# Performance work log

Measured on AMD Instinct MI355X. Metric: run time of the kernel, lower is better.

## Reference

```python
"""Interleaved hybrid decoder trunk: four pre-norm residual layers; layer i uses token mixer (i mod 4) and every layer ends with a gated ConvFFN.
Mixers: 0 multi-scale causal pooling (PoolFormer), 1 diagonal complex SSM (S5), 2 RG-LRU recurrent block (Hawk/Griffin), 3 stick-breaking attention with QK-norm.
Input x: (BATCH, SEQ, D_MODEL) float32. Output: (BATCH, SEQ, D_MODEL).
"""
import math
import jax, jax.numpy as jnp
from jax import lax

D_MODEL = 1024
BATCH = 16
SEQ = 2048
DEPTH = 4

N_MIXERS = 4
EPS = 1e-6
POOL_WINDOWS = (2, 4, 8, 16)
POOL_GROUP = D_MODEL // len(POOL_WINDOWS)
S5_GROUP = 16
S5_GROUPS = D_MODEL // S5_GROUP
S5_STATE = 64
S5_DT_MIN = 1e-3
S5_DT_MAX = 1e-1
LRU_WIDTH = D_MODEL
LRU_BLOCKS = 4
LRU_BLOCK = LRU_WIDTH // LRU_BLOCKS
LRU_CONV = 4
LRU_C = 8.0
SB_HEADS = 16
SB_HEAD_DIM = D_MODEL // SB_HEADS
SB_Q_BLOCK = 128
FFN_HIDDEN = 2816
FFN_CONV = 3


def n_layers_of(m):
    return len(range(m, DEPTH, N_MIXERS))


def rms_norm(x, g):
    xf = x.astype(jnp.float32)
    y = xf * lax.rsqrt(jnp.mean(xf * xf, axis=-1, keepdims=True) + EPS)
    return (y * g.astype(jnp.float32)).astype(x.dtype)


def causal_depthwise_conv(x, w, b):
    k_width = w.shape[0]
    seq = x.shape[1]
    xp = jnp.pad(x, ((0, 0), (k_width - 1, 0), (0, 0)))
    y = b
    for k in range(k_width):
        y = y + w[k] * xp[:, k:k + seq]
    return y


def linear_scan_combine(left, right):
    a_l, b_l = left
    a_r, b_r = right
    return a_r * a_l, a_r * b_l + b_r


def pool_mixer(x, w, b, scale):
    bsz, seq, _ = x.shape
    xf = x.astype(jnp.float32)
    cs = jnp.pad(jnp.cumsum(xf, axis=1), ((0, 0), (1, 0), (0, 0)))
    pos = jnp.arange(seq)
    groups = []
    for gi, w_len in enumerate(POOL_WINDOWS):
        c = cs[..., gi * POOL_GROUP:(gi + 1) * POOL_GROUP]
        lo = jnp.maximum(pos + 1 - w_len, 0)
        window_sum = c[:, 1:] - jnp.take(c, lo, axis=1)
        count = (pos + 1 - lo).astype(jnp.float32)[:, None]
        groups.append(window_sum / count - xf[..., gi * POOL_GROUP:(gi + 1) * POOL_GROUP])
    d = jnp.stack(groups, axis=2)
    y = jnp.einsum('bsgc,gcd->bsgd', d, w.astype(jnp.float32)).reshape(bsz, seq, D_MODEL) + b
    return (scale * y).astype(x.dtype)


def s5_mixer(x, lam_re, lam_im, log_dt, b_re, b_im, c_re, c_im, d_skip, w_out, b_out):
    f32 = jnp.float32
    bsz, seq, _ = x.shape
    xf = x.astype(f32)
    u = xf.reshape(bsz, seq, S5_GROUPS, S5_GROUP)
    lam = lax.complex(jnp.minimum(lam_re.astype(f32), -1e-4), lam_im.astype(f32))
    dt = jnp.exp(log_dt.astype(f32))[:, None]
    lam_bar = jnp.exp(lam * dt)
    b_bar = ((lam_bar - 1.0) / lam)[..., None] * lax.complex(b_re.astype(f32), b_im.astype(f32))
    bu = lax.complex(jnp.einsum('bsgh,gph->bsgp', u, jnp.real(b_bar)),
                     jnp.einsum('bsgh,gph->bsgp', u, jnp.imag(b_bar)))
    a = jnp.broadcast_to(lam_bar, (seq,) + lam_bar.shape)[None]
    _, states = lax.associative_scan(linear_scan_combine, (a, bu), axis=1)
    y = (jnp.einsum('bsgp,ghp->bsgh', jnp.real(states), c_re.astype(f32))
         - jnp.einsum('bsgp,ghp->bsgh', jnp.imag(states), c_im.astype(f32)))
    y = y.reshape(bsz, seq, D_MODEL) + d_skip.astype(f32) * xf
    y = jax.nn.gelu(y).astype(x.dtype)
    val, gate = jnp.split(y @ w_out + b_out, 2, axis=-1)
    return val * jax.nn.sigmoid(gate)


def rglru_mixer(x, w_in, conv_w, conv_b, w_a, b_a, w_x, b_x, lam, w_out):
    f32 = jnp.float32
    bsz, seq, _ = x.shape
    gate_branch, rec = jnp.split(x @ w_in, 2, axis=-1)
    rec = causal_depthwise_conv(rec, conv_w, conv_b).astype(f32)
    rb = rec.reshape(bsz, seq, LRU_BLOCKS, LRU_BLOCK)
    r = jax.nn.sigmoid(jnp.einsum('bsnc,ncd->bsnd', rb, w_a.astype(f32)).reshape(bsz, seq, LRU_WIDTH) + b_a)
    i = jax.nn.sigmoid(jnp.einsum('bsnc,ncd->bsnd', rb, w_x.astype(f32)).reshape(bsz, seq, LRU_WIDTH) + b_x)
    log_a = -LRU_C * r * jax.nn.softplus(-lam.astype(f32))
    a = jnp.exp(log_a)
    mult = jnp.sqrt(-jnp.expm1(2.0 * log_a))
    _, h = lax.associative_scan(linear_scan_combine, (a, mult * (i * rec)), axis=1)
    y = jax.nn.gelu(gate_branch.astype(f32)) * h
    return y.astype(x.dtype) @ w_out


def stick_breaking_mixer(x, w_qkv, q_g, k_g, w_o):
    bsz, seq, _ = x.shape
    q, k, v = jnp.split(x @ w_qkv, 3, axis=-1)
    to_heads = lambda t: t.reshape(bsz, seq, SB_HEADS, SB_HEAD_DIM).transpose(0, 2, 1, 3)
    q = rms_norm(to_heads(q), q_g)
    k = rms_norm(to_heads(k), k_g)
    v = to_heads(v)
    scale = 1.0 / math.sqrt(SB_HEAD_DIM)
    outs = []
    for start in range(0, seq, SB_Q_BLOCK):
        end = start + SB_Q_BLOCK
        kb, vb = k[:, :, :end], v[:, :, :end]
        z = jnp.einsum('bhtd,bhsd->bhts', q[:, :, start:end], kb).astype(jnp.float32) * scale
        t_pos = start + jnp.arange(SB_Q_BLOCK)[:, None]
        s_pos = jnp.arange(end)[None, :]
        mask = s_pos < t_pos
        log_1m_beta = jnp.where(mask, jax.nn.log_sigmoid(-z), 0.0)
        rest = lax.cumsum(log_1m_beta, axis=3, reverse=True) - log_1m_beta
        att = jnp.where(mask, jnp.exp(jax.nn.log_sigmoid(z) + rest), 0.0)
        outs.append(jnp.einsum('bhts,bhsd->bhtd', att.astype(v.dtype), vb))
    o = jnp.concatenate(outs, axis=2).transpose(0, 2, 1, 3).reshape(bsz, seq, D_MODEL)
    return o @ w_o


def conv_ffn(x, w_in, conv_w, conv_b, w_out):
    h = causal_depthwise_conv(x @ w_in, conv_w, conv_b)
    val, gate = jnp.split(h, 2, axis=-1)
    return (jax.nn.silu(gate) * val) @ w_out


def setup_inputs(seed: int = 0) -> dict:
    key = jax.random.key(seed)
    ks = iter(jax.random.split(key, 40))
    nrm = lambda shape, std: jax.random.normal(next(ks), shape, jnp.float32) * std
    gain = lambda shape: 1.0 + nrm(shape, 0.02)
    nA, nB, nC, nD = (n_layers_of(m) for m in range(N_MIXERS))
    G, P, H = S5_GROUPS, S5_STATE, S5_GROUP
    a0 = jax.random.uniform(next(ks), (nC, LRU_WIDTH), jnp.float32, 0.9, 0.999)
    return {
        "x": nrm((BATCH, SEQ, D_MODEL), 1.0),
        "norm_mix_g": gain((DEPTH, D_MODEL)),
        "norm_ffn_g": gain((DEPTH, D_MODEL)),
        "pool_w": nrm((nA, len(POOL_WINDOWS), POOL_GROUP, POOL_GROUP), POOL_GROUP ** -0.5),
        "pool_b": nrm((nA, D_MODEL), 0.01),
        "pool_scale": 1.0 + nrm((nA, D_MODEL), 0.1),
        "s5_lam_re": -0.5 + nrm((nA * 0 + nB, G, P), 0.01),
        "s5_lam_im": math.pi * jnp.arange(P, dtype=jnp.float32) + nrm((nB, G, P), 0.01),
        "s5_log_dt": jax.random.uniform(next(ks), (nB, G), jnp.float32, math.log(S5_DT_MIN), math.log(S5_DT_MAX)),
        "s5_b_re": nrm((nB, G, P, H), (2 * H) ** -0.5),
        "s5_b_im": nrm((nB, G, P, H), (2 * H) ** -0.5),
        "s5_c_re": nrm((nB, G, H, P), P ** -0.5),
        "s5_c_im": nrm((nB, G, H, P), P ** -0.5),
        "s5_d": nrm((nB, D_MODEL), 1.0),
        "s5_w_out": nrm((nB, D_MODEL, 2 * D_MODEL), D_MODEL ** -0.5),
        "s5_b_out": nrm((nB, 2 * D_MODEL), 0.01),
        "lru_w_in": nrm((nC, D_MODEL, 2 * LRU_WIDTH), D_MODEL ** -0.5),
        "lru_conv_w": nrm((nC, LRU_CONV, LRU_WIDTH), LRU_CONV ** -0.5),
        "lru_conv_b": nrm((nC, LRU_WIDTH), 0.01),
        "lru_w_a": nrm((nC, LRU_BLOCKS, LRU_BLOCK, LRU_BLOCK), LRU_BLOCK ** -0.5),
        "lru_b_a": nrm((nC, LRU_WIDTH), 0.01),
        "lru_w_x": nrm((nC, LRU_BLOCKS, LRU_BLOCK, LRU_BLOCK), LRU_BLOCK ** -0.5),
        "lru_b_x": nrm((nC, LRU_WIDTH), 0.01),
        "lru_lam": jnp.log(a0) - jnp.log1p(-a0),
        "lru_w_out": nrm((nC, LRU_WIDTH, D_MODEL), LRU_WIDTH ** -0.5),
        "sb_w_qkv": nrm((nD, D_MODEL, 3 * D_MODEL), D_MODEL ** -0.5),
        "sb_q_g": gain((nD, SB_HEAD_DIM)),
        "sb_k_g": gain((nD, SB_HEAD_DIM)),
        "sb_w_o": nrm((nD, D_MODEL, D_MODEL), D_MODEL ** -0.5),
        "ffn_w_in": nrm((DEPTH, D_MODEL, 2 * FFN_HIDDEN), D_MODEL ** -0.5),
        "ffn_conv_w": nrm((DEPTH, FFN_CONV, 2 * FFN_HIDDEN), FFN_CONV ** -0.5),
        "ffn_conv_b": nrm((DEPTH, 2 * FFN_HIDDEN), 0.01),
        "ffn_w_out": nrm((DEPTH, FFN_HIDDEN, D_MODEL), FFN_HIDDEN ** -0.5),
    }


def reference(x, norm_mix_g, norm_ffn_g,
              pool_w, pool_b, pool_scale,
              s5_lam_re, s5_lam_im, s5_log_dt, s5_b_re, s5_b_im, s5_c_re, s5_c_im, s5_d, s5_w_out, s5_b_out,
              lru_w_in, lru_conv_w, lru_conv_b, lru_w_a, lru_b_a, lru_w_x, lru_b_x, lru_lam, lru_w_out,
              sb_w_qkv, sb_q_g, sb_k_g, sb_w_o,
              ffn_w_in, ffn_conv_w, ffn_conv_b, ffn_w_out):
    for layer in range(DEPTH):
        m, j = layer % N_MIXERS, layer // N_MIXERS
        h = rms_norm(x, norm_mix_g[layer])
        if m == 0:
            y = pool_mixer(h, pool_w[j], pool_b[j], pool_scale[j])
        elif m == 1:
            y = s5_mixer(h, s5_lam_re[j], s5_lam_im[j], s5_log_dt[j], s5_b_re[j], s5_b_im[j],
                         s5_c_re[j], s5_c_im[j], s5_d[j], s5_w_out[j], s5_b_out[j])
        elif m == 2:
            y = rglru_mixer(h, lru_w_in[j], lru_conv_w[j], lru_conv_b[j], lru_w_a[j], lru_b_a[j],
                            lru_w_x[j], lru_b_x[j], lru_lam[j], lru_w_out[j])
        else:
            y = stick_breaking_mixer(h, sb_w_qkv[j], sb_q_g[j], sb_k_g[j], sb_w_o[j])
        x = x + y.astype(x.dtype)
        f = conv_ffn(rms_norm(x, norm_ffn_g[layer]), ffn_w_in[layer], ffn_conv_w[layer], ffn_conv_b[layer], ffn_w_out[layer])
        x = x + f.astype(x.dtype)
    return x
```

## Files before the change

### kernel.hip

```cpp
#include <hip/hip_runtime.h>
#include <hip/hip_cooperative_groups.h>
#include <cstdio>
#include <cstring>
namespace cg = cooperative_groups;

#define LAS __attribute__((address_space(3)))
typedef unsigned short bf16_t;
typedef short bf16x8 __attribute__((ext_vector_type(8)));
typedef short bf16x4 __attribute__((ext_vector_type(4)));
typedef float f32x4 __attribute__((ext_vector_type(4)));
typedef float f32x16 __attribute__((ext_vector_type(16)));
typedef unsigned u32x4 __attribute__((ext_vector_type(4)));
typedef unsigned u32x2 __attribute__((ext_vector_type(2)));

constexpr int T = 32768, D = 1024, SEQ = 2048, FH = 2816, F2 = 5632;
constexpr int NTHREADS = 512;
constexpr int LDS_BYTES = 147456;
constexpr int XCH_OFF = 131072, MISC_OFF = 131072 + 8192;
constexpr size_t MiB = 1u << 20;
constexpr size_t WS_WPOOL = 1 * MiB, WS_WS5 = 2 * MiB, WS_WLIN = 6 * MiB, WS_WGATE = 10 * MiB, WS_WLOUT = 11 * MiB,
                 WS_WQKV = 13 * MiB, WS_WWO = 19 * MiB, WS_WF1 = 21 * MiB, WS_WF2 = 65 * MiB,
                 WS_HN = 96 * MiB, WS_BIG = 160 * MiB, WS_RAW = 480 * MiB, WS_END = 492 * MiB;
constexpr size_t ACT = 64 * MiB;

typedef __bf16 bf16v2_t __attribute__((ext_vector_type(2)));
__device__ __forceinline__ unsigned cvt_pk_bf16(float lo, float hi) { const bf16v2_t v = {(__bf16)lo, (__bf16)hi}; return __builtin_bit_cast(unsigned, v); }
__device__ __forceinline__ float bf2f(unsigned short b) { return __uint_as_float(((unsigned)b) << 16); }
__device__ __forceinline__ float bflo(unsigned w) { return __uint_as_float(w << 16); }
__device__ __forceinline__ float bfhi(unsigned w) { return __uint_as_float(w & 0xffff0000u); }
__device__ __forceinline__ float sigmoidf_(float x) { return __builtin_amdgcn_rcpf(1.0f + __expf(-x)); }
__device__ __forceinline__ float gelu_tanh(float x) { const float k = 1.5957691216f * (x + 0.044715f * x * x * x); return x * __builtin_amdgcn_rcpf(1.0f + __expf(-k)); }
__device__ __forceinline__ float wave_sum(float v) {
#pragma unroll
    for (int o = 1; o < 64; o <<= 1) v += __shfl_xor(v, o);
    return v;
}
__device__ __forceinline__ int otid() { int t = threadIdx.x; asm volatile("" : "+v"(t)); return t; }
template <int CTRL> __device__ __forceinline__ float dpp_upd(float old, float src) {
    return __int_as_float(__builtin_amdgcn_update_dpp(__float_as_int(old), __float_as_int(src), CTRL, 0xf, 0xf, false));
}
template <int CTRL> __device__ __forceinline__ float dpp0(float src) { return __int_as_float(__builtin_amdgcn_update_dpp(0, __float_as_int(src), CTRL, 0xf, 0xf, true)); }
__device__ __forceinline__ float prev1(float prev, float cur) { const float t = dpp_upd<0x121>(0.f, prev); return dpp_upd<0x111>(t, cur); }
__device__ __forceinline__ float prev2(float prev, float cur) { const float t = dpp_upd<0x122>(0.f, prev); return dpp_upd<0x112>(t, cur); }

namespace pg8 {
constexpr int BM = 256, BK = 64, HALF = 128, HTB = HALF * BK * 2, STAGE_BYTES = 8 * HTB, NXCD = 8, WGM = 8;
__host__ __device__ __forceinline__ int lds_byte(int r, int c) { const int st = (r >> 4) * 2 + (c >> 5), rr = r & 15, cc = c & 31, ob = rr * 64 + cc * 2; return st * 1024 + (ob ^ (((ob >> 9) & 1) << 5)); }
__host__ __device__ __forceinline__ void stage_rc(int b, int& R, int& C) { const int st = b / 1024, sb = b % 1024, swz = sb ^ (((sb >> 9) & 1) << 5); R = (st >> 1) * 16 + swz / 64; C = (st & 1) * 32 + (swz % 64) / 2; }
__host__ __device__ __forceinline__ int perm32(int rho) { const int n = rho >> 4, i = rho & 15; return 8 * (i >> 2) + 4 * n + (i & 3); }
struct Unit { int pm, pn; };
struct Gemm { const bf16_t* A; const bf16_t* Bt; int M, N, K, lda, ldb, a_shift, a_step; };
struct StaticOrder {
    int nM, nN, nwg, G, c;
    __device__ __forceinline__ void init(int M, int N, int G_, int c_) { nM = M / BM; nN = N / BM; nwg = nM * nN; G = G_; c = c_; }
    __device__ __forceinline__ bool next(int i, Unit& u) const {
// ... 135 lines not shown
#pragma unroll
                    for (int bj = 0; bj < 2; ++bj)
#pragma unroll
                        for (int n = 0; n < 2; ++n) *(f32x4*)(out + (size_t)(row0 + ai * 128 + (2 * mh + m) * 16) * D + col0 + bj * 128 + n * 16) = bs[m][bj][n] + sv[bj][n] * (acc[ai][bj][2 * mh + m][n] + bv[bj][n]);
                asm volatile("" ::: "memory"); }
    }
};
struct EpiGateRes {
    static constexpr bool PERM = true, ROWPERM = false;
    float* x; const float* bias;
    __device__ __forceinline__ void operator()(AccRef acc, const Unit& u, int wr, int wc, int fr, int fq) const {
        const int row0 = u.pm * 256 + wr * 64 + fr, col0 = u.pn * 128 + wc * 32 + 8 * fq;
        f32x4 bv[2], bg[2];
#pragma unroll
        for (int n = 0; n < 2; ++n) { bv[n] = *(const f32x4*)(bias + col0 + 4 * n); bg[n] = *(const f32x4*)(bias + D + col0 + 4 * n); }
#pragma unroll
        for (int ai = 0; ai < 2; ++ai) {
            f32x4 xs[4][2];
#pragma unroll
            for (int m = 0; m < 4; ++m)
#pragma unroll
                for (int n = 0; n < 2; ++n) xs[m][n] = *(const f32x4*)(x + (size_t)(row0 + ai * 128 + m * 16) * D + col0 + 4 * n);
#pragma unroll
            for (int m = 0; m < 4; ++m)
#pragma unroll
                for (int n = 0; n < 2; ++n) { f32x4 xv = xs[m][n]; const f32x4 v = acc[ai][0][m][n] + bv[n], gt = acc[ai][1][m][n] + bg[n];
#pragma unroll
                    for (int j = 0; j < 4; ++j) xv[j] += v[j] * sigmoidf_(gt[j]);
                    *(f32x4*)(x + (size_t)(row0 + ai * 128 + m * 16) * D + col0 + 4 * n) = xv; }
            asm volatile("" ::: "memory"); }
    }
};
struct EpiLruIn {
    static constexpr bool PERM = true, ROWPERM = false;
    bf16_t* GG; bf16_t* RP;
    __device__ __forceinline__ void operator()(AccRef acc, const Unit& u, int wr, int wc, int fr, int fq) const {
        const int row0 = u.pm * 256 + wr * 64 + fr; const bool isg = u.pn < 4;
        bf16_t* dst = isg ? GG : RP; const int col0 = (u.pn & 3) * 256 + wc * 32 + 8 * fq;
#pragma unroll
        for (int ai = 0; ai < 2; ++ai)
#pragma unroll
            for (int m = 0; m < 4; ++m) { bf16_t* rp = dst + (size_t)(row0 + ai * 128 + m * 16) * D + col0;
#pragma unroll
                for (int bj = 0; bj < 2; ++bj) { f32x4 v0 = acc[ai][bj][m][0], v1 = acc[ai][bj][m][1];
                    if (isg) {
#pragma unroll
                        for (int j = 0; j < 4; ++j) { v0[j] = gelu_tanh(v0[j]); v1[j] = gelu_tanh(v1[j]); } }
                    u32x4 w; w.x = cvt_pk_bf16(v0[0], v0[1]); w.y = cvt_pk_bf16(v0[2], v0[3]); w.z = cvt_pk_bf16(v1[0], v1[1]); w.w = cvt_pk_bf16(v1[2], v1[3]);
                    *(u32x4*)(rp + bj * 128) = w; } }
    }
};
struct EpiGates {
    static constexpr bool PERM = true, ROWPERM = false;
    const bf16_t* REC; bf16_t* LA; bf16_t* BV; const float* b_a; const float* b_x; const float* lam;
    __device__ __forceinline__ void operator()(AccRef acc, const Unit& u, int wr, int wc, int fr, int fq) const {
        const int row0 = u.pm * 256 + wr * 64 + fr, col0 = u.pn * 128 + wc * 32 + 8 * fq;
        u32x4 rws[2][4];
#pragma unroll
        for (int ai = 0; ai < 2; ++ai)
#pragma unroll
            for (int m = 0; m < 4; ++m) rws[ai][m] = *(const u32x4*)(REC + (size_t)(row0 + ai * 128 + m * 16) * D + col0);
#pragma unroll
        for (int n = 0; n < 2; ++n) {
            const f32x4 ba = *(const f32x4*)(b_a + col0 + 4 * n), bx = *(const f32x4*)(b_x + col0 + 4 * n), l = *(const f32x4*)(lam + col0 + 4 * n);
            f32x4 k8;
#pragma unroll
            for (int j = 0; j < 4; ++j) k8[j] = -8.0f * __logf(1.0f + __expf(-l[j]));
#pragma unroll
            for (int ai = 0; ai < 2; ++ai)
#pragma unroll
                for (int m = 0; m < 4; ++m) { const size_t off = (size_t)(row0 + ai * 128 + m * 16) * D + col0 + 4 * n;
                    float lo[4], bo[4];
#pragma unroll
                    for (int j = 0; j < 4; ++j) { const unsigned w = rws[ai][m][2 * n + (j >> 1)]; const float rec = (j & 1) ? bfhi(w) : bflo(w);
                        const float r = sigmoidf_(acc[ai][0][m][n][j] + ba[j]), ig = sigmoidf_(acc[ai][1][m][n][j] + bx[j]);
                        const float la = k8[j] * r; const float mult = __builtin_sqrtf(1.0f - __expf(2.0f * la));
                        lo[j] = la; bo[j] = mult * ig * rec; }
                    *(u32x2*)(LA + off) = (u32x2){cvt_pk_bf16(lo[0], lo[1]), cvt_pk_bf16(lo[2], lo[3])}; *(u32x2*)(BV + off) = (u32x2){cvt_pk_bf16(bo[0], bo[1]), cvt_pk_bf16(bo[2], bo[3])}; }
        }
    }
};
struct EpiQKV {
// ... 126 lines not shown
__device__ __forceinline__ void xcd_barrier(const XcdBarrier& b) {
    asm volatile("s_waitcnt vmcnt(0) lgkmcnt(0)" ::: "memory");
    __syncthreads();
    if (threadIdx.x == 0) {
        unsigned* bar = b.bar;
        __builtin_amdgcn_s_waitcnt(0);
        unsigned nloc = b.st[0], nx = b.st[1];
        if (nloc == 0u) { xcd_barrier_complete(bar, b.x, nloc, nx); b.st[0] = nloc; b.st[1] = nx; }
        const unsigned old = xb_add(&bar[XB_XSUB(b.x)], 1u);
        const unsigned gen = old / nloc;
        if (old + 1u == (gen + 1u) * nloc) {
            __builtin_amdgcn_fence(__ATOMIC_RELEASE, "agent");
            asm volatile("s_waitcnt vmcnt(0)" ::: "memory");
            const unsigned og = xb_add(&bar[XB_TOP], 1u);
            const unsigned tg = og / nx;
            if (og + 1u == (tg + 1u) * nx) xb_add(&bar[XB_TOPGEN], 1u);
            else XB_SPIN(xb_ld(&bar[XB_TOPGEN]) == tg, bar);
            __builtin_amdgcn_fence(__ATOMIC_ACQUIRE, "agent");
            xb_add(&bar[XB_XGEN(b.x)], 1u);
            asm volatile("s_waitcnt vmcnt(0)" ::: "memory");
        } else {
            XB_SPIN(xb_ld(&bar[XB_XGEN(b.x)]) == gen, bar);
            __builtin_amdgcn_fence(__ATOMIC_ACQUIRE, "agent");
            asm volatile("s_waitcnt vmcnt(0)" ::: "memory");
        }
    }
    __syncthreads();
}

struct Job { const float* src; bf16_t* dst; int K, ld, nrows, map, hh, item0; };
constexpr int NJOBS = 33;
struct Params {
    const float* in[33]; float* out; unsigned char* ws;
    Job jobs[NJOBS]; int nitems; int pad;
};

__device__ __forceinline__ int map_col(int map, int hh, int j) {
    if (map == 0) return j;
    if (map == 1) { const int pn = j >> 8, bj = (j >> 7) & 1, i = j & 127; return bj * hh + 128 * pn + i; }
    const int pn = j >> 8, cl = j & 255, bj = cl >> 7, h4 = (cl & 127) >> 5, i = cl & 31; return 256 * pn + 64 * h4 + 32 * bj + i;
}

__device__ __forceinline__ void weights_phase(const Params& P, LAS unsigned char* lds) {
    const int tid__ = otid(); const int lane = tid__ & 63, wave = tid__ >> 6;
    LAS float* scr = (LAS float*)(lds + wave * 8448);
    const int gw = blockIdx.x * 8 + wave, ngw = gridDim.x * 8;
    for (int it = gw; it < P.nitems; it += ngw) {
        int ji = 0;
#pragma unroll 1
        for (int q = 1; q < NJOBS; ++q) if (it >= P.jobs[q].item0) ji = q;
        const Job jb = P.jobs[ji];
        const int r = it - jb.item0, nblk = jb.nrows / 32, kb = r / nblk, nb = r % nblk, k0 = 64 * kb, n0 = 32 * nb, c0 = map_col(jb.map, jb.hh, n0);
#pragma unroll 8
        for (int i = 0; i < 32; ++i) { const int kk = 2 * i + (lane >> 5); scr[kk * 33 + (lane & 31)] = jb.src[(size_t)(k0 + kk) * jb.ld + c0 + (lane & 31)]; }
        asm volatile("s_waitcnt lgkmcnt(0)" ::: "memory");
        const int c = lane & 7;
#pragma unroll
        for (int j = 0; j < 4; ++j) { const int n = (lane >> 3) + 8 * j; const LAS float* s = scr + (8 * c) * 33 + n;
            u32x4 o; o.x = cvt_pk_bf16(s[0 * 33], s[1 * 33]); o.y = cvt_pk_bf16(s[2 * 33], s[3 * 33]); o.z = cvt_pk_bf16(s[4 * 33], s[5 * 33]); o.w = cvt_pk_bf16(s[6 * 33], s[7 * 33]);
            *(u32x4*)(jb.dst + (size_t)(n0 + n) * jb.K + k0 + 8 * c) = o; }
        asm volatile("s_waitcnt lgkmcnt(0)" ::: "memory");
    }
}
__device__ __forceinline__ void rmsnorm_phase(const float* x, const float* g, bf16_t* hn) {
    const int tid__ = otid(); const int lane = tid__ & 63, wave = tid__ >> 6;
    const int gw = blockIdx.x * 8 + wave, ngw = gridDim.x * 8;
    f32x4 gv[4];
#pragma unroll
    for (int j = 0; j < 4; ++j) gv[j] = *((const f32x4*)g + lane + 64 * j);
    f32x4 v[4];
    if (gw < T) {
#pragma unroll
        for (int j = 0; j < 4; ++j) v[j] = ((const f32x4*)(x + (size_t)gw * D) + lane)[64 * j]; }
    for (int m = gw; m < T; m += ngw) {
        f32x4 vn[4];
        const int mn = (m + ngw < T) ? m + ngw : m;
#pragma unroll
        for (int j = 0; j < 4; ++j) vn[j] = ((const f32x4*)(x + (size_t)mn * D) + lane)[64 * j];
        float s = 0.f;
#pragma unroll
// ... 10 lines not shown
    const u32x4 w = *(const u32x4*)p;
#pragma unroll
    for (int i = 0; i < 4; ++i) { v[2 * i] = bflo(w[i]); v[2 * i + 1] = bfhi(w[i]); }
}
__device__ __forceinline__ void st8(bf16_t* p, const float (&v)[8]) {
    u32x4 w; w.x = cvt_pk_bf16(v[0], v[1]); w.y = cvt_pk_bf16(v[2], v[3]); w.z = cvt_pk_bf16(v[4], v[5]); w.w = cvt_pk_bf16(v[6], v[7]);
    *(u32x4*)p = w;
}
__device__ __forceinline__ void pool_phase(const bf16_t* hn, bf16_t* dd) {
    for (int gid = blockIdx.x * NTHREADS + otid(); gid < (T / 32) * 128; gid += gridDim.x * NTHREADS) {
        const int col8 = gid & 127, chunk = gid >> 7, w = 2 << (col8 >> 5), t0 = chunk * 32, pos0 = t0 & (SEQ - 1);
        const bf16_t* hp = hn + (size_t)t0 * D + col8 * 8; bf16_t* dp = dd + (size_t)t0 * D + col8 * 8;
        float s[8];
#pragma unroll
        for (int i = 0; i < 8; ++i) s[i] = 0.f;
        if (pos0) for (int k = 1; k <= w; ++k) { float v[8]; ld8(hp - (size_t)k * D, v);
#pragma unroll
            for (int i = 0; i < 8; ++i) s[i] += v[i]; }
        for (int i = 0; i < 32; ++i) {
            float cur[8]; ld8(hp + (size_t)i * D, cur); const int pos = pos0 + i;
#pragma unroll
            for (int q = 0; q < 8; ++q) s[q] += cur[q];
            if (pos >= w) { float v[8]; ld8(hp + (size_t)(i - w) * D, v);
#pragma unroll
                for (int q = 0; q < 8; ++q) s[q] -= v[q]; }
            const float inv = 1.0f / (float)(pos + 1 < w ? pos + 1 : w);
            float o[8];
#pragma unroll
            for (int q = 0; q < 8; ++q) o[q] = s[q] * inv - cur[q];
            st8(dp + (size_t)i * D, o);
        }
    }
}
__device__ __forceinline__ void lruconv_phase(const bf16_t* pre, const float* cw, const float* cb, bf16_t* rec) {
    for (int gid = blockIdx.x * NTHREADS + otid(); gid < (T / 32) * 128; gid += gridDim.x * NTHREADS) {
        const int col8 = gid & 127, chunk = gid >> 7, t0 = chunk * 32, pos0 = t0 & (SEQ - 1);
        const bf16_t* hp = pre + (size_t)t0 * D + col8 * 8; bf16_t* dp = rec + (size_t)t0 * D + col8 * 8;
        float w0[8], w1[8], w2[8], w3[8], bb[8], p3[8], p2[8], p1[8];
#pragma unroll
        for (int i = 0; i < 8; ++i) { w0[i] = cw[col8 * 8 + i]; w1[i] = cw[D + col8 * 8 + i]; w2[i] = cw[2 * D + col8 * 8 + i]; w3[i] = cw[3 * D + col8 * 8 + i]; bb[i] = cb[col8 * 8 + i]; p3[i] = 0.f; p2[i] = 0.f; p1[i] = 0.f; }
        if (pos0) { ld8(hp - 3 * (size_t)D, p3); ld8(hp - 2 * (size_t)D, p2); ld8(hp - (size_t)D, p1); }
        for (int i = 0; i < 32; ++i) {
            float cur[8], o[8]; ld8(hp + (size_t)i * D, cur);
#pragma unroll
            for (int q = 0; q < 8; ++q) { o[q] = bb[q] + w0[q] * p3[q] + w1[q] * p2[q] + w2[q] * p1[q] + w3[q] * cur[q]; p3[q] = p2[q]; p2[q] = p1[q]; p1[q] = cur[q]; }
            st8(dp + (size_t)i * D, o);
        }
    }
}
__device__ __forceinline__ void lruscan_phase(const bf16_t* LA, const bf16_t* BV, bf16_t* GG, LAS unsigned char* lds) {
    LAS float* sA = (LAS float*)lds; LAS float* sB = sA + 64 * 64;
    const int tid__ = otid(); const int c8 = tid__ & 7, tc = tid__ >> 3;
    for (int unit = blockIdx.x; unit < 256; unit += gridDim.x) {
        const int b = unit >> 4, cgp = unit & 15;
        const size_t base = ((size_t)b * SEQ + tc * 32) * D + cgp * 64 + c8 * 8;
        float sl[8], Bv[8], h[8];
#pragma unroll
        for (int q = 0; q < 8; ++q) { sl[q] = 0.f; Bv[q] = 0.f; h[q] = 0.f; }
#pragma unroll 4
        for (int i = 0; i < 32; ++i) { float la[8], bb[8]; ld8(LA + base + (size_t)i * D, la); ld8(BV + base + (size_t)i * D, bb);
#pragma unroll
            for (int q = 0; q < 8; ++q) { Bv[q] = __expf(la[q]) * Bv[q] + bb[q]; sl[q] += la[q]; } }
#pragma unroll
        for (int q = 0; q < 8; ++q) { sA[tc * 64 + c8 * 8 + q] = __expf(sl[q]); sB[tc * 64 + c8 * 8 + q] = Bv[q]; }
        __syncthreads();
        for (int j = 0; j < tc; ++j) {
            const f32x4 a0 = *(const LAS f32x4*)(sA + j * 64 + c8 * 8), a1 = *(const LAS f32x4*)(sA + j * 64 + c8 * 8 + 4), b0 = *(const LAS f32x4*)(sB + j * 64 + c8 * 8), b1 = *(const LAS f32x4*)(sB + j * 64 + c8 * 8 + 4);
#pragma unroll
            for (int q = 0; q < 4; ++q) { h[q] = a0[q] * h[q] + b0[q]; h[4 + q] = a1[q] * h[4 + q] + b1[q]; } }
#pragma unroll 4
        for (int i = 0; i < 32; ++i) { float la[8], bb[8], gg[8], y[8]; ld8(LA + base + (size_t)i * D, la); ld8(BV + base + (size_t)i * D, bb); ld8(GG + base + (size_t)i * D, gg);
#pragma unroll
            for (int q = 0; q < 8; ++q) { h[q] = __expf(la[q]) * h[q] + bb[q]; y[q] = gg[q] * h[q]; }
            st8(GG + base + (size_t)i * D, y); }
        __syncthreads();
    }
}
__device__ __forceinline__ void ffn_fix_panel(const float* raw, const float* cw, const float* cb, bf16_t* Aout, int pm) {
    if ((pm & 7) == 0) return;
    const int tid = otid();
    float x0[11][2], x1[11][2], x2[11][2], w0[11][2], w1[11][2], w2[11][2], bb[11][2];
#pragma unroll
    for (int k = 0; k < 11; ++k) {
        const int idx = tid + k * NTHREADS, hc = idx % FH, rr = idx / FH, pn = hc >> 7, cl = hc & 127;
        const float* cur = raw + (size_t)(pm * 22 + pn) * 1024; const float* prv = raw + (size_t)((pm - 1) * 22 + pn) * 1024;
#pragma unroll
        for (int part = 0; part < 2; ++part) { const int off = part * 128 + cl, col = part * FH + hc;
            x0[k][part] = cur[rr * 256 + off]; x1[k][part] = rr ? cur[off] : prv[3 * 256 + off]; x2[k][part] = rr ? prv[3 * 256 + off] : prv[2 * 256 + off];
            bb[k][part] = cb[col]; w2[k][part] = cw[2 * F2 + col]; w1[k][part] = cw[F2 + col]; w0[k][part] = cw[col]; }
    }
#pragma unroll
    for (int k = 0; k < 11; ++k) {
        const int idx = tid + k * NTHREADS, hc = idx % FH, rr = idx / FH;
        const float hv = bb[k][0] + w2[k][0] * x0[k][0] + w1[k][0] * x1[k][0] + w0[k][0] * x2[k][0];
        const float hg = bb[k][1] + w2[k][1] * x0[k][1] + w1[k][1] * x1[k][1] + w0[k][1] * x2[k][1];
        const float o = hg * sigmoidf_(hg) * hv;
        Aout[(size_t)(pm * 256 + rr) * FH + hc] = (bf16_t)(cvt_pk_bf16(o, 0.f) & 0xffffu);
    }
}

__device__ __forceinline__ void s5_phase(const Params& P, const bf16_t* hn, bf16_t* ys, LAS unsigned char* lds) {
    const int tid__ = otid(); const int lane = tid__ & 63, wave = tid__ >> 6;
    if (wave >= 4) return;
    LAS unsigned* S = (LAS unsigned*)(lds + wave * 8704);
    const float* lam_re = P.in[6]; const float* lam_im = P.in[7]; const float* log_dt = P.in[8]; const float* b_re = P.in[9]; const float* b_im = P.in[10];
    const float* c_re = P.in[11]; const float* c_im = P.in[12]; const float* dsk = P.in[13];
    const int c32 = lane & 31, hf = lane >> 5, c16 = lane & 15, q4 = lane >> 4;
    for (int unit = blockIdx.x * 4 + wave; unit < 1024; unit += gridDim.x * 4) {
        const int b = unit >> 6, g = unit & 63;
        const float dt = expf(log_dt[g]);
        float ar, ai;
        { const float lr = fminf(lam_re[g * 64 + lane], -1e-4f), li = lam_im[g * 64 + lane]; const float er = expf(lr * dt); ar = er * cosf(li * dt); ai = er * sinf(li * dt); }
        bf16x8 Bre[2], Bim[2];
#pragma unroll
        for (int pb = 0; pb < 2; ++pb) {
            const int pp = pb * 32 + c32;
            const float lr = fminf(lam_re[g * 64 + pp], -1e-4f), li = lam_im[g * 64 + pp]; const float er = expf(lr * dt);
            const float nr = er * cosf(li * dt) - 1.0f, ni = er * sinf(li * dt), dd = lr * lr + li * li;
            const float cr = (nr * lr + ni * li) / dd, ci = (ni * lr - nr * li) / dd;
            const float* br = b_re + (size_t)(g * 64 + pp) * 16 + 8 * hf; const float* bi = b_im + (size_t)(g * 64 + pp) * 16 + 8 * hf;
            unsigned wr_[4], wi_[4];
#pragma unroll
            for (int i = 0; i < 4; ++i) { const float r0 = br[2 * i], i0 = bi[2 * i], r1 = br[2 * i + 1], i1 = bi[2 * i + 1];
                wr_[i] = cvt_pk_bf16(cr * r0 - ci * i0, cr * r1 - ci * i1); wi_[i] = cvt_pk_bf16(cr * i0 + ci * r0, cr * i1 + ci * r1); }
            Bre[pb] = __builtin_bit_cast(bf16x8, (u32x4){wr_[0], wr_[1], wr_[2], wr_[3]}); Bim[pb] = __builtin_bit_cast(bf16x8, (u32x4){wi_[0], wi_[1], wi_[2], wi_[3]});
        }
        bf16x8 Cf[4];
#pragma unroll
        for (int kb = 0; kb < 4; ++kb) { const int p0 = kb * 16 + 4 * q4; const float* cr = c_re + (size_t)(g * 16 + c16) * 64 + p0; const float* ci = c_im + (size_t)(g * 16 + c16) * 64 + p0;
            Cf[kb] = __builtin_bit_cast(bf16x8, (u32x4){cvt_pk_bf16(cr[0], -ci[0]), cvt_pk_bf16(cr[1], -ci[1]), cvt_pk_bf16(cr[2], -ci[2]), cvt_pk_bf16(cr[3], -ci[3])}); }
        float dk[4];
#pragma unroll
        for (int r = 0; r < 4; ++r) dk[r] = dsk[g * 16 + 4 * q4 + r];
        float sr = 0.f, si = 0.f;
        const bf16_t* hb = hn + (size_t)b * SEQ * D + g * 16; bf16_t* yb = ys + (size_t)b * SEQ * D + g * 16;
        bf16x8 ufn = *(const bf16x8*)(hb + (size_t)c32 * D + 8 * hf);
// ... 114 lines not shown
                for (int ks = 0; ks < 2; ++ks) {
                    const bf16x8 pf = __builtin_bit_cast(bf16x8, (u32x4){cvt_pk_bf16(att[8 * ks], att[8 * ks + 1]), cvt_pk_bf16(att[8 * ks + 2], att[8 * ks + 3]), cvt_pk_bf16(att[8 * ks + 4], att[8 * ks + 5]), cvt_pk_bf16(att[8 * ks + 6], att[8 * ks + 7])});
                    o0 = __builtin_amdgcn_mfma_f32_32x32x16_bf16(vf[0][ks], pf, o0, 0, 0, 0); o1 = __builtin_amdgcn_mfma_f32_32x32x16_bf16(vf[1][ks], pf, o1, 0, 0, 0); }
                if (__all(R < -120.0f)) break;
            }
            bf16_t* op = O + (size_t)(b * SEQ + t0 + c32) * D + h * 64 + 4 * hf;
#pragma unroll
            for (int q = 0; q < 4; ++q) {
                u32x2 w0; w0.x = cvt_pk_bf16(o0[4 * q], o0[4 * q + 1]); w0.y = cvt_pk_bf16(o0[4 * q + 2], o0[4 * q + 3]); *(u32x2*)(op + 8 * q) = w0;
                u32x2 w1; w1.x = cvt_pk_bf16(o1[4 * q], o1[4 * q + 1]); w1.y = cvt_pk_bf16(o1[4 * q + 2], o1[4 * q + 3]); *(u32x2*)(op + 32 + 8 * q) = w1; }
        }
    }
}


__global__ void __launch_bounds__(NTHREADS, 2) fwd_megakernel(Params P) {
    extern __shared__ __attribute__((aligned(16))) unsigned char lds_raw[];
    LAS unsigned char* lds = (LAS unsigned char*)lds_raw;
    cg::grid_group grid = cg::this_grid();
    unsigned char* ws = P.ws;
    bf16_t* HN = (bf16_t*)(ws + WS_HN);
    bf16_t* B0 = (bf16_t*)(ws + WS_BIG); bf16_t* B1 = (bf16_t*)(ws + WS_BIG + ACT); bf16_t* B2 = (bf16_t*)(ws + WS_BIG + 2 * ACT); bf16_t* B3 = (bf16_t*)(ws + WS_BIG + 3 * ACT); bf16_t* B4 = (bf16_t*)(ws + WS_BIG + 4 * ACT);
    float* RAW = (float*)(ws + WS_RAW);
    float* X = P.out;
    const int G = gridDim.x, bx = blockIdx.x;
    pg8::StaticOrder S;
    volatile LAS unsigned* MISC = (volatile LAS unsigned*)(lds + MISC_OFF);
    if (threadIdx.x < 2) MISC[threadIdx.x] = 0u;
    __syncthreads();
    const XcdBarrier bar = xcd_barrier_post((unsigned*)ws, MISC);
    grid.sync();
#define SYNC() xcd_barrier(bar)

    weights_phase(P, lds);
    rmsnorm_phase(P.in[0], P.in[1], HN);
    SYNC();
#define FFN_BLOCK(layer, LASTSYNC) do { \
        rmsnorm_phase(X, P.in[2] + (layer) * D, HN); \
        SYNC(); \
        const float* cw = P.in[30] + (size_t)(layer) * 3 * F2; const float* cb = P.in[31] + (size_t)(layer) * F2; \
        { pg8::Gemm g{HN, (const bf16_t*)(ws + WS_WF1) + (size_t)(layer) * F2 * D, T, F2, 1024, D, D, 0, 0}; S.init(T, F2, G, bx); \
          EpiFfn1 E{B0, cw, cb, RAW, (LAS float*)(lds + XCH_OFF)}; pg8::gemm_phase(lds, g, S, E); } \
        SYNC(); \
        { pg8::Gemm g{B0, (const bf16_t*)(ws + WS_WF2) + (size_t)(layer) * D * FH, T, 1024, FH, FH, FH, 0, 0}; S.init(T, 1024, G, bx); \
          { Unit fu; int lastpm = -1; for (int i = 0; S.next(i, fu); ++i) if (fu.pm != lastpm) { ffn_fix_panel(RAW, cw, cb, B0, fu.pm); lastpm = fu.pm; } } \
          asm volatile("s_waitcnt vmcnt(0)" ::: "memory"); __syncthreads(); \
          EpiRes E{X, X, nullptr, nullptr}; pg8::gemm_phase(lds, g, S, E); } \
        if (LASTSYNC) SYNC(); } while (0)

    pool_phase(HN, B0);
    SYNC();
    { pg8::Gemm g{B0, (const bf16_t*)(ws + WS_WPOOL), T, 1024, 256, D, 256, 0, 512}; S.init(T, 1024, G, bx);
      EpiRes E{P.in[0], X, P.in[5], P.in[4]}; pg8::gemm_phase(lds, g, S, E); }
    SYNC();
    FFN_BLOCK(0, true);
    rmsnorm_phase(X, P.in[1] + 1 * D, HN);
    SYNC();
    s5_phase(P, HN, B0, lds);
    SYNC();
    { pg8::Gemm g{B0, (const bf16_t*)(ws + WS_WS5), T, 2048, 1024, D, D, 0, 0}; S.init(T, 2048, G, bx);
      EpiGateRes E{X, P.in[15]}; pg8::gemm_phase(lds, g, S, E); }
    SYNC();
    FFN_BLOCK(1, true);
    rmsnorm_phase(X, P.in[1] + 2 * D, HN);
    SYNC();
    { pg8::Gemm g{HN, (const bf16_t*)(ws + WS_WLIN), T, 2048, 1024, D, D, 0, 0}; S.init(T, 2048, G, bx);
      EpiLruIn E{B0, B1}; pg8::gemm_phase(lds, g, S, E); }
    SYNC();
    lruconv_phase(B1, P.in[17], P.in[18], B2);
    SYNC();
    { pg8::Gemm g{B2, (const bf16_t*)(ws + WS_WGATE), T, 2048, 256, D, 256, 1, 512}; S.init(T, 2048, G, bx);
      EpiGates E{B2, B3, B4, P.in[20], P.in[22], P.in[23]}; pg8::gemm_phase(lds, g, S, E); }
    SYNC();
    lruscan_phase(B3, B4, B0, lds);
    SYNC();
    { pg8::Gemm g{B0, (const bf16_t*)(ws + WS_WLOUT), T, 1024, 1024, D, D, 0, 0}; S.init(T, 1024, G, bx);
      EpiRes E{X, X, nullptr, nullptr}; pg8::gemm_phase(lds, g, S, E); }
    SYNC();
    FFN_BLOCK(2, true);
    rmsnorm_phase(X, P.in[1] + 3 * D, HN);
    SYNC();
    { pg8::Gemm g{HN, (const bf16_t*)(ws + WS_WQKV), T, 3072, 1024, D, D, 0, 0}; S.init(T, 3072, G, bx);
      EpiQKV E{B0, P.in[26], P.in[27]}; pg8::gemm_phase(lds, g, S, E); }
    SYNC();
    attn_phase(B0, B1, B2, B3, B4, lds);
    SYNC();
    { pg8::Gemm g{B4, (const bf16_t*)(ws + WS_WWO), T, 1024, 1024, D, D, 0, 0}; S.init(T, 1024, G, bx);
      EpiRes E{X, X, nullptr, nullptr}; pg8::gemm_phase(lds, g, S, E); }
    SYNC();
    FFN_BLOCK(3, false);
}

extern "C" void kernel_launch(void* const* d_in, const int* in_sizes, int n_in, void* d_out, int out_size, void* d_ws, size_t ws_size, hipStream_t stream) {
    static int grid = 0;
    if (grid == 0) {
        if (n_in != 33 || out_size != T * D || ws_size < WS_END) { fprintf(stderr, "kernel_launch: unexpected shapes (n_in %d out %d ws %zu)\n", n_in, out_size, ws_size); grid = -1; return; }
        int dev = 0, cus = 0, per_cu = 0;
        (void)hipGetDevice(&dev); (void)hipDeviceGetAttribute(&cus, hipDeviceAttributeMultiprocessorCount, dev);
        if (hipFuncSetAttribute((const void*)fwd_megakernel, hipFuncAttributeMaxDynamicSharedMemorySize, LDS_BYTES) != hipSuccess) { fprintf(stderr, "kernel_launch: hipFuncSetAttribute failed\n"); grid = -1; return; }
        (void)hipOccupancyMaxActiveBlocksPerMultiprocessor(&per_cu, (const void*)fwd_megakernel, NTHREADS, LDS_BYTES);
        (void)hipGetLastError();
        if (per_cu < 1) per_cu = 1;
        grid = cus * per_cu;
        if (grid > 256) grid = 256;
    }
    if (grid < 0) return;
    Params p; memset(&p, 0, sizeof(p));
    for (int i = 0; i < 33; ++i) p.in[i] = (const float*)d_in[i];
    p.out = (float*)d_out; p.ws = (unsigned char*)d_ws;
    unsigned char* ws = (unsigned char*)d_ws;
    int nj = 0, items = 0;
    auto add = [&](const float* src, bf16_t* dst, int K, int ld, int nrows, int map, int hh) {
        Job& j = p.jobs[nj++]; j.src = src; j.dst = dst; j.K = K; j.ld = ld; j.nrows = nrows; j.map = map; j.hh = hh; j.item0 = items; items += (K / 64) * (nrows / 32); };
    for (int l = 0; l < 4; ++l) add(p.in[29] + (size_t)l * D * F2, (bf16_t*)(ws + WS_WF1) + (size_t)l * F2 * D, 1024, F2, F2, 1, FH);
    for (int l = 0; l < 4; ++l) add(p.in[32] + (size_t)l * FH * D, (bf16_t*)(ws + WS_WF2) + (size_t)l * D * FH, FH, D, D, 0, 0);
    for (int gI = 0; gI < 4; ++gI) add(p.in[3] + (size_t)gI * 65536, (bf16_t*)(ws + WS_WPOOL) + (size_t)gI * 65536, 256, 256, 256, 0, 0);
    add(p.in[14], (bf16_t*)(ws + WS_WS5), 1024, 2048, 2048, 1, 1024);
    add(p.in[16], (bf16_t*)(ws + WS_WLIN), 1024, 2048, 2048, 0, 0);
    for (int pn = 0; pn < 8; ++pn) for (int bj = 0; bj < 2; ++bj)
        add((bj ? p.in[21] : p.in[19]) + (size_t)(pn >> 1) * 65536 + (pn & 1) * 128, (bf16_t*)(ws + WS_WGATE) + (size_t)(pn * 256 + bj * 128) * 256, 256, 256, 128, 0, 0);
    add(p.in[24], (bf16_t*)(ws + WS_WLOUT), 1024, 1024, 1024, 0, 0);
    add(p.in[25], (bf16_t*)(ws + WS_WQKV), 1024, 3072, 3072, 2, 0);
    add(p.in[28], (bf16_t*)(ws + WS_WWO), 1024, 1024, 1024, 0, 0);
    p.nitems = items;
    if (hipMemsetAsync(d_ws, 0, 16384, stream) != hipSuccess) { fprintf(stderr, "kernel_launch: memset failed\n"); return; }
    void* args[] = {&p};
    hipError_t e = hipLaunchCooperativeKernel((const void*)fwd_megakernel, dim3(grid), dim3(NTHREADS), args, LDS_BYTES, stream);
    if (e != hipSuccess) fprintf(stderr, "cooperative launch failed: %s (grid %d)\n", hipGetErrorString(e), grid);
}
```

Measured before the change: 4.035 ms.

## Fuse RG-LRU causal conv into input GEMM epilogue and overlap weight conversion with S5

The RG-LRU depthwise causal conv is now computed inside the input-projection GEMM epilogue. It uses a row-permuted accumulator layout, DPP lane shifts, and an LDS exchange across waves. Panel-boundary rows are patched afterwards from raw fp32 values saved to a workspace. This removes a separate conv pass and one grid barrier. Separately, weight conversion for later layers is deferred and done by the idle waves (4-7) during the S5 phase, shortening the startup weight phase. The trade-off is more epilogue complexity, extra barriers inside the epilogue, and a fix-up pass before the gate GEMM.

```diff
diff --git a/kernel.hip b/kernel.hip
--- a/kernel.hip
+++ b/kernel.hip
@@ -16,11 +16,11 @@
 constexpr int T = 32768, D = 1024, SEQ = 2048, FH = 2816, F2 = 5632;
 constexpr int NTHREADS = 512;
 constexpr int LDS_BYTES = 147456;
-constexpr int XCH_OFF = 131072, MISC_OFF = 131072 + 8192;
+constexpr int XCH_OFF = 131072, MISC_OFF = 131072 + 12288;
 constexpr size_t MiB = 1u << 20;
 constexpr size_t WS_WPOOL = 1 * MiB, WS_WS5 = 2 * MiB, WS_WLIN = 6 * MiB, WS_WGATE = 10 * MiB, WS_WLOUT = 11 * MiB,
                  WS_WQKV = 13 * MiB, WS_WWO = 19 * MiB, WS_WF1 = 21 * MiB, WS_WF2 = 65 * MiB,
-                 WS_HN = 96 * MiB, WS_BIG = 160 * MiB, WS_RAW = 480 * MiB, WS_END = 492 * MiB;
+                 WS_HN = 96 * MiB, WS_BIG = 160 * MiB, WS_RAW = 480 * MiB, WS_RAWL = 492 * MiB, WS_END = 496 * MiB;
 constexpr size_t ACT = 64 * MiB;
 
 typedef __bf16 bf16v2_t __attribute__((ext_vector_type(2)));
@@ -222,22 +222,75 @@
     }
 };
 struct EpiLruIn {
-    static constexpr bool PERM = true, ROWPERM = false;
-    bf16_t* GG; bf16_t* RP;
+    static constexpr bool PERM = true, ROWPERM = true;
+    bf16_t* GG; bf16_t* REC; const float* cw; const float* cb; float* rawl; LAS float* xch;
     __device__ __forceinline__ void operator()(AccRef acc, const Unit& u, int wr, int wc, int fr, int fq) const {
-        const int row0 = u.pm * 256 + wr * 64 + fr; const bool isg = u.pn < 4;
-        bf16_t* dst = isg ? GG : RP; const int col0 = (u.pn & 3) * 256 + wc * 32 + 8 * fq;
-#pragma unroll
-        for (int ai = 0; ai < 2; ++ai)
-#pragma unroll
-            for (int m = 0; m < 4; ++m) { bf16_t* rp = dst + (size_t)(row0 + ai * 128 + m * 16) * D + col0;
-#pragma unroll
-                for (int bj = 0; bj < 2; ++bj) { f32x4 v0 = acc[ai][bj][m][0], v1 = acc[ai][bj][m][1];
-                    if (isg) {
-#pragma unroll
-                        for (int j = 0; j < 4; ++j) { v0[j] = gelu_tanh(v0[j]); v1[j] = gelu_tanh(v1[j]); } }
-                    u32x4 w; w.x = cvt_pk_bf16(v0[0], v0[1]); w.y = cvt_pk_bf16(v0[2], v0[3]); w.z = cvt_pk_bf16(v1[0], v1[1]); w.w = cvt_pk_bf16(v1[2], v1[3]);
-                    *(u32x4*)(rp + bj * 128) = w; } }
+        const int row0 = u.pm * 256 + wr * 64 + 4 * fr, clb = wc * 32 + 8 * fq, col0 = (u.pn & 3) * 256 + clb;
+        if (u.pn < 4) {
+#pragma unroll
+            for (int ai = 0; ai < 2; ++ai)
+#pragma unroll
+                for (int m = 0; m < 4; ++m) { bf16_t* rp = GG + (size_t)(row0 + ai * 128 + m) * D + col0;
+#pragma unroll
+                    for (int bj = 0; bj < 2; ++bj) { f32x4 v0 = acc[ai][bj][m][0], v1 = acc[ai][bj][m][1];
+#pragma unroll
+                        for (int j = 0; j < 4; ++j) { v0[j] = gelu_tanh(v0[j]); v1[j] = gelu_tanh(v1[j]); }
+                        u32x4 w; w.x = cvt_pk_bf16(v0[0], v0[1]); w.y = cvt_pk_bf16(v0[2], v0[3]); w.z = cvt_pk_bf16(v1[0], v1[1]); w.w = cvt_pk_bf16(v1[2], v1[3]);
+                        *(u32x4*)(rp + bj * 128) = w; } }
+            return;
+        }
+        if (fr == 15) {
+#pragma unroll
+            for (int ai = 0; ai < 2; ++ai)
+#pragma unroll
+                for (int bj = 0; bj < 2; ++bj)
+#pragma unroll
+                    for (int n = 0; n < 2; ++n)
+#pragma unroll
+                        for (int q = 0; q < 3; ++q) *(LAS f32x4*)(xch + ((ai * 2 + wr) * 3 + q) * 256 + bj * 128 + clb + 4 * n) = acc[ai][bj][1 + q][n];
+        }
+        float* rawu = rawl + (size_t)(u.pm * 4 + (u.pn - 4)) * 6 * 256;
+        if (wr == 0 && fr == 0) {
+#pragma unroll
+            for (int bj = 0; bj < 2; ++bj)
+#pragma unroll
+                for (int n = 0; n < 2; ++n)
+#pragma unroll
+                    for (int q = 0; q < 3; ++q) *(f32x4*)(rawu + q * 256 + bj * 128 + clb + 4 * n) = acc[0][bj][q][n];
+        }
+        if (wr == 1 && fr == 15) {
+#pragma unroll
+            for (int bj = 0; bj < 2; ++bj)
+#pragma unroll
+                for (int n = 0; n < 2; ++n)
+#pragma unroll
+                    for (int q = 0; q < 3; ++q) *(f32x4*)(rawu + (3 + q) * 256 + bj * 128 + clb + 4 * n) = acc[1][bj][1 + q][n];
+        }
+        asm volatile("s_waitcnt lgkmcnt(0)" ::: "memory"); __builtin_amdgcn_s_barrier(); __builtin_amdgcn_s_barrier(); asm volatile("" ::: "memory");
+#pragma unroll
+        for (int bj = 0; bj < 2; ++bj)
+#pragma unroll
+            for (int n = 0; n < 2; ++n) {
+                const int c0 = col0 + bj * 128 + 4 * n;
+                const f32x4 w0 = *(const f32x4*)(cw + c0), w1 = *(const f32x4*)(cw + D + c0), w2 = *(const f32x4*)(cw + 2 * D + c0), w3 = *(const f32x4*)(cw + 3 * D + c0), bb = *(const f32x4*)(cb + c0);
+#pragma unroll
+                for (int ai = 0; ai < 2; ++ai) {
+                    f32x4 h1 = (f32x4){0.f, 0.f, 0.f, 0.f}, h2 = h1, h3 = h1;
+                    const int pb = ai * 2 + wr - 1;
+                    if (pb >= 0 && fr == 0) { const LAS float* xp = xch + (pb * 3) * 256 + bj * 128 + clb + 4 * n; h1 = *(const LAS f32x4*)(xp); h2 = *(const LAS f32x4*)(xp + 256); h3 = *(const LAS f32x4*)(xp + 512); }
+                    float o[4][4];
+#pragma unroll
+                    for (int j = 0; j < 4; ++j) {
+                        const float v0 = acc[ai][bj][0][n][j], v1 = acc[ai][bj][1][n][j], v2 = acc[ai][bj][2][n][j], v3 = acc[ai][bj][3][n][j];
+                        const float p3 = dpp_upd<0x111>(h3[j], v3), p2 = dpp_upd<0x111>(h2[j], v2), p1 = dpp_upd<0x111>(h1[j], v1);
+                        o[0][j] = bb[j] + w3[j] * v0 + w2[j] * p3 + w1[j] * p2 + w0[j] * p1;
+                        o[1][j] = bb[j] + w3[j] * v1 + w2[j] * v0 + w1[j] * p3 + w0[j] * p2;
+                        o[2][j] = bb[j] + w3[j] * v2 + w2[j] * v1 + w1[j] * v0 + w0[j] * p3;
+                        o[3][j] = bb[j] + w3[j] * v3 + w2[j] * v2 + w1[j] * v1 + w0[j] * v0; }
+#pragma unroll
+                    for (int m = 0; m < 4; ++m) *(u32x2*)(REC + (size_t)(row0 + ai * 128 + m) * D + c0) = (u32x2){cvt_pk_bf16(o[m][0], o[m][1]), cvt_pk_bf16(o[m][2], o[m][3])};
+                }
+            }
     }
 };
 struct EpiGates {
@@ -430,7 +483,7 @@
 constexpr int NJOBS = 33;
 struct Params {
     const float* in[33]; float* out; unsigned char* ws;
-    Job jobs[NJOBS]; int nitems; int pad;
+    Job jobs[NJOBS]; int nitems; int nitems_a;
 };
 
 __device__ __forceinline__ int map_col(int map, int hh, int j) {
@@ -439,11 +492,8 @@
     const int pn = j >> 8, cl = j & 255, bj = cl >> 7, h4 = (cl & 127) >> 5, i = cl & 31; return 256 * pn + 64 * h4 + 32 * bj + i;
 }
 
-__device__ __forceinline__ void weights_phase(const Params& P, LAS unsigned char* lds) {
-    const int tid__ = otid(); const int lane = tid__ & 63, wave = tid__ >> 6;
-    LAS float* scr = (LAS float*)(lds + wave * 8448);
-    const int gw = blockIdx.x * 8 + wave, ngw = gridDim.x * 8;
-    for (int it = gw; it < P.nitems; it += ngw) {
+__device__ __forceinline__ void weights_phase(const Params& P, LAS float* scr, int lane, int it0, int it1, int w, int nw) {
+    for (int it = it0 + w; it < it1; it += nw) {
         int ji = 0;
 #pragma unroll 1
         for (int q = 1; q < NJOBS; ++q) if (it >= P.jobs[q].item0) ji = q;
@@ -520,20 +570,23 @@
         }
     }
 }
-__device__ __forceinline__ void lruconv_phase(const bf16_t* pre, const float* cw, const float* cb, bf16_t* rec) {
-    for (int gid = blockIdx.x * NTHREADS + otid(); gid < (T / 32) * 128; gid += gridDim.x * NTHREADS) {
-        const int col8 = gid & 127, chunk = gid >> 7, t0 = chunk * 32, pos0 = t0 & (SEQ - 1);
-        const bf16_t* hp = pre + (size_t)t0 * D + col8 * 8; bf16_t* dp = rec + (size_t)t0 * D + col8 * 8;
-        float w0[8], w1[8], w2[8], w3[8], bb[8], p3[8], p2[8], p1[8];
-#pragma unroll
-        for (int i = 0; i < 8; ++i) { w0[i] = cw[col8 * 8 + i]; w1[i] = cw[D + col8 * 8 + i]; w2[i] = cw[2 * D + col8 * 8 + i]; w3[i] = cw[3 * D + col8 * 8 + i]; bb[i] = cb[col8 * 8 + i]; p3[i] = 0.f; p2[i] = 0.f; p1[i] = 0.f; }
-        if (pos0) { ld8(hp - 3 * (size_t)D, p3); ld8(hp - 2 * (size_t)D, p2); ld8(hp - (size_t)D, p1); }
-        for (int i = 0; i < 32; ++i) {
-            float cur[8], o[8]; ld8(hp + (size_t)i * D, cur);
-#pragma unroll
-            for (int q = 0; q < 8; ++q) { o[q] = bb[q] + w0[q] * p3[q] + w1[q] * p2[q] + w2[q] * p1[q] + w3[q] * cur[q]; p3[q] = p2[q]; p2[q] = p1[q]; p1[q] = cur[q]; }
-            st8(dp + (size_t)i * D, o);
-        }
+__device__ __forceinline__ void lru_fix_panel(const float* rawl, const float* cw, const float* cb, bf16_t* REC, int pm) {
+    if ((pm & 7) == 0) return;
+    const int tid = otid();
+    float x[6][4], w[6][4], bb[6];
+#pragma unroll
+    for (int k = 0; k < 6; ++k) {
+        const int idx = tid + k * NTHREADS, c = idx & 1023, rr = idx >> 10, pnl = c >> 8, cl = c & 255;
+        const float* cur = rawl + (size_t)(pm * 4 + pnl) * 6 * 256 + cl; const float* prv = rawl + (size_t)((pm - 1) * 4 + pnl) * 6 * 256 + cl;
+#pragma unroll
+        for (int d = 0; d < 4; ++d) { const int q = rr - d; x[k][d] = q >= 0 ? cur[q * 256] : prv[(6 + q) * 256]; w[k][d] = cw[(3 - d) * D + c]; }
+        bb[k] = cb[c];
+    }
+#pragma unroll
+    for (int k = 0; k < 6; ++k) {
+        const int idx = tid + k * NTHREADS, c = idx & 1023, rr = idx >> 10;
+        const float o = bb[k] + w[k][0] * x[k][0] + w[k][1] * x[k][1] + w[k][2] * x[k][2] + w[k][3] * x[k][3];
+        REC[(size_t)(pm * 256 + rr) * D + c] = (bf16_t)(cvt_pk_bf16(o, 0.f) & 0xffffu);
     }
 }
 __device__ __forceinline__ void lruscan_phase(const bf16_t* LA, const bf16_t* BV, bf16_t* GG, LAS unsigned char* lds) {
@@ -589,7 +642,7 @@
 
 __device__ __forceinline__ void s5_phase(const Params& P, const bf16_t* hn, bf16_t* ys, LAS unsigned char* lds) {
     const int tid__ = otid(); const int lane = tid__ & 63, wave = tid__ >> 6;
-    if (wave >= 4) return;
+    if (wave >= 4) { weights_phase(P, (LAS float*)(lds + 65536 + (wave - 4) * 8448), lane, P.nitems_a, P.nitems, blockIdx.x * 4 + (wave - 4), gridDim.x * 4); return; }
     LAS unsigned* S = (LAS unsigned*)(lds + wave * 8704);
     const float* lam_re = P.in[6]; const float* lam_im = P.in[7]; const float* log_dt = P.in[8]; const float* b_re = P.in[9]; const float* b_im = P.in[10];
     const float* c_re = P.in[11]; const float* c_im = P.in[12]; const float* dsk = P.in[13];
@@ -770,7 +823,8 @@
     grid.sync();
 #define SYNC() xcd_barrier(bar)
 
-    weights_phase(P, lds);
+    { const int tid__ = otid(); const int lane = tid__ & 63, wave = tid__ >> 6;
+      weights_phase(P, (LAS float*)(lds + wave * 8448), lane, 0, P.nitems_a, blockIdx.x * 8 + wave, gridDim.x * 8); }
     rmsnorm_phase(P.in[0], P.in[1], HN);
     SYNC();
 #define FFN_BLOCK(layer, LASTSYNC) do { \
@@ -803,11 +857,11 @@
     rmsnorm_phase(X, P.in[1] + 2 * D, HN);
     SYNC();
     { pg8::Gemm g{HN, (const bf16_t*)(ws + WS_WLIN), T, 2048, 1024, D, D, 0, 0}; S.init(T, 2048, G, bx);
-      EpiLruIn E{B0, B1}; pg8::gemm_phase(lds, g, S, E); }
-    SYNC();
-    lruconv_phase(B1, P.in[17], P.in[18], B2);
+      EpiLruIn E{B0, B2, P.in[17], P.in[18], (float*)(ws + WS_RAWL), (LAS float*)(lds + XCH_OFF)}; pg8::gemm_phase(lds, g, S, E); }
     SYNC();
     { pg8::Gemm g{B2, (const bf16_t*)(ws + WS_WGATE), T, 2048, 256, D, 256, 1, 512}; S.init(T, 2048, G, bx);
+      { Unit fu; int lastpm = -1; for (int i = 0; S.next(i, fu); ++i) if (fu.pm != lastpm) { lru_fix_panel((const float*)(ws + WS_RAWL), P.in[17], P.in[18], B2, fu.pm); lastpm = fu.pm; } }
+      asm volatile("s_waitcnt vmcnt(0)" ::: "memory"); __syncthreads();
       EpiGates E{B2, B3, B4, P.in[20], P.in[22], P.in[23]}; pg8::gemm_phase(lds, g, S, E); }
     SYNC();
     lruscan_phase(B3, B4, B0, lds);
@@ -850,10 +904,13 @@
     int nj = 0, items = 0;
     auto add = [&](const float* src, bf16_t* dst, int K, int ld, int nrows, int map, int hh) {
         Job& j = p.jobs[nj++]; j.src = src; j.dst = dst; j.K = K; j.ld = ld; j.nrows = nrows; j.map = map; j.hh = hh; j.item0 = items; items += (K / 64) * (nrows / 32); };
-    for (int l = 0; l < 4; ++l) add(p.in[29] + (size_t)l * D * F2, (bf16_t*)(ws + WS_WF1) + (size_t)l * F2 * D, 1024, F2, F2, 1, FH);
-    for (int l = 0; l < 4; ++l) add(p.in[32] + (size_t)l * FH * D, (bf16_t*)(ws + WS_WF2) + (size_t)l * D * FH, FH, D, D, 0, 0);
+    for (int l = 0; l < 2; ++l) add(p.in[29] + (size_t)l * D * F2, (bf16_t*)(ws + WS_WF1) + (size_t)l * F2 * D, 1024, F2, F2, 1, FH);
+    for (int l = 0; l < 2; ++l) add(p.in[32] + (size_t)l * FH * D, (bf16_t*)(ws + WS_WF2) + (size_t)l * D * FH, FH, D, D, 0, 0);
     for (int gI = 0; gI < 4; ++gI) add(p.in[3] + (size_t)gI * 65536, (bf16_t*)(ws + WS_WPOOL) + (size_t)gI * 65536, 256, 256, 256, 0, 0);
     add(p.in[14], (bf16_t*)(ws + WS_WS5), 1024, 2048, 2048, 1, 1024);
+    p.nitems_a = items;
+    for (int l = 2; l < 4; ++l) add(p.in[29] + (size_t)l * D * F2, (bf16_t*)(ws + WS_WF1) + (size_t)l * F2 * D, 1024, F2, F2, 1, FH);
+    for (int l = 2; l < 4; ++l) add(p.in[32] + (size_t)l * FH * D, (bf16_t*)(ws + WS_WF2) + (size_t)l * D * FH, FH, D, D, 0, 0);
     add(p.in[16], (bf16_t*)(ws + WS_WLIN), 1024, 2048, 2048, 0, 0);
     for (int pn = 0; pn < 8; ++pn) for (int bj = 0; bj < 2; ++bj)
         add((bj ? p.in[21] : p.in[19]) + (size_t)(pn >> 1) * 65536 + (pn & 1) * 128, (bf16_t*)(ws + WS_WGATE) + (size_t)(pn * 256 + bj * 128) * 256, 256, 256, 128, 0, 0);
```

Measured after the change: 4.033 ms, median of 2. Within noise of the previous version (-0.1%).
